# Kernel optimization log

Hardware: AMD Instinct MI355X
Metric: run time of the kernel (lower is better)

## Reference

```python
"""Hybrid decoder layer with parallel head groups (Hymba-style integration).

One RMSNorm'd input feeds ONE combined input projection whose columns are
partitioned between two token-mixer head groups:
  * group A: short gated convolution mixer (LFM2 / Hymba short-conv):
      y_A = B * conv_w3(C * x_A), depthwise causal width-3 conv over positions
  * group B: real-gated linear recurrent unit (Griffin RG-LRU):
      u = conv_w4(x_B) (causal depthwise), r_t, i_t from block-diagonal maps,
      a_t = sigmoid(L)^(8 r_t), h_t = a_t h_{t-1} + sqrt(1-a_t^2) (i_t u_t)
Each group also receives a SiLU gate path of its own width (Mamba-block style).
Group outputs are head-wise RMS-normalised with learned gains (Hymba's
per-branch norm + scale), multiplied by their SiLU gates, concatenated over
head groups and mapped by ONE output projection. Plain residual add, final RMSNorm.

Inputs:  x (BATCH, SEQ, D_MODEL) float32 plus parameters (see setup_inputs).
Output:  (BATCH, SEQ, D_MODEL) float32.
"""
import jax, jax.numpy as jnp
from jax import lax

D_MODEL = 1024
BATCH = 8
SEQ = 4096
DEPTH = 1

EXPAND = 2
D_MIX = EXPAND * D_MODEL
D_CONV = D_MIX // 2
D_LRU = D_MIX - D_CONV
N_CONV_HEADS = 8
N_LRU_HEADS = 16
LRU_HEAD_DIM = D_LRU // N_LRU_HEADS
SHORT_CONV_WIDTH = 3
LRU_CONV_WIDTH = 4
RG_LRU_C = 8.0
RMS_EPS = 1e-6
IN_COLS = 4 * D_CONV + 2 * D_LRU


def rms_norm(x, g):
    xf = x.astype(jnp.float32)
    xf = xf * lax.rsqrt(jnp.mean(xf * xf, axis=-1, keepdims=True) + RMS_EPS)
    return xf.astype(x.dtype) * g


def headwise_rms_norm(y, n_heads, g):
    b, s, d = y.shape
    yh = y.reshape(b, s, n_heads, d // n_heads).astype(jnp.float32)
    yh = yh * lax.rsqrt(jnp.mean(yh * yh, axis=-1, keepdims=True) + RMS_EPS)
    return yh.reshape(b, s, d).astype(y.dtype) * g


def causal_depthwise_conv(u, w):
    """u: (B, S, C); w: (K, C). out_t = sum_k w[k] * u_{t-(K-1)+k}."""
    k_width = w.shape[0]
    s = u.shape[1]
    up = jnp.pad(u, ((0, 0), (k_width - 1, 0), (0, 0)))
    out = up[:, 0:s, :] * w[0]
    for k in range(1, k_width):
        out = out + up[:, k:k + s, :] * w[k]
    return out


def short_conv_mixer(b_gate, c_gate, x_in, conv_w):
    return b_gate * causal_depthwise_conv(c_gate * x_in, conv_w)


def _lru_combine(left, right):
    a1, b1 = left
    a2, b2 = right
    return a1 * a2, a2 * b1 + b2


def rg_lru_mixer(x_in, conv_w, conv_b, w_a, b_a, w_i, b_i, lam):
    bsz, s, d = x_in.shape
    u = causal_depthwise_conv(x_in, conv_w) + conv_b
    uh = u.reshape(bsz, s, N_LRU_HEADS, LRU_HEAD_DIM)
    r = jax.nn.sigmoid(jnp.einsum('bshd,hde->bshe', uh, w_a).reshape(bsz, s, d) + b_a)
    i = jax.nn.sigmoid(jnp.einsum('bshd,hde->bshe', uh, w_i).reshape(bsz, s, d) + b_i)
    log_a = RG_LRU_C * r.astype(jnp.float32) * jax.nn.log_sigmoid(lam.astype(jnp.float32))
    a = jnp.exp(log_a)
    mult = jnp.sqrt(-jnp.expm1(2.0 * log_a))
    drive = mult * (i * u).astype(jnp.float32)
    _, h = lax.associative_scan(_lru_combine, (a, drive), axis=1)
    return h.astype(x_in.dtype)


def setup_inputs(seed: int = 0) -> dict:
    key = jax.random.key(seed)
    ks = jax.random.split(key, 16)
    f32 = jnp.float32
    x = jax.random.normal(ks[0], (BATCH, SEQ, D_MODEL), f32)
    ln_g = 1.0 + 0.02 * jax.random.normal(ks[1], (D_MODEL,), f32)
    w_in = jax.random.normal(ks[2], (D_MODEL, IN_COLS), f32) * D_MODEL ** -0.5
    conv_w = jax.random.normal(ks[3], (SHORT_CONV_WIDTH, D_CONV), f32) * SHORT_CONV_WIDTH ** -0.5
    lru_conv_w = jax.random.normal(ks[4], (LRU_CONV_WIDTH, D_LRU), f32) * LRU_CONV_WIDTH ** -0.5
    lru_conv_b = 0.02 * jax.random.normal(ks[5], (D_LRU,), f32)
    w_a = jax.random.normal(ks[6], (N_LRU_HEADS, LRU_HEAD_DIM, LRU_HEAD_DIM), f32) * LRU_HEAD_DIM ** -0.5
    b_a = 0.02 * jax.random.normal(ks[7], (D_LRU,), f32)
    w_i = jax.random.normal(ks[8], (N_LRU_HEADS, LRU_HEAD_DIM, LRU_HEAD_DIM), f32) * LRU_HEAD_DIM ** -0.5
    b_i = 0.02 * jax.random.normal(ks[9], (D_LRU,), f32)
    a_init = jax.random.uniform(ks[10], (D_LRU,), f32, minval=0.9, maxval=0.999)
    lam = jnp.log(a_init) - jnp.log1p(-a_init)
    conv_out_g = 1.0 + 0.02 * jax.random.normal(ks[11], (D_CONV,), f32)
    lru_out_g = 1.0 + 0.02 * jax.random.normal(ks[12], (D_LRU,), f32)
    w_out = jax.random.normal(ks[13], (D_MIX, D_MODEL), f32) * D_MIX ** -0.5
    final_g = 1.0 + 0.02 * jax.random.normal(ks[14], (D_MODEL,), f32)
    return {"x": x, "ln_g": ln_g, "w_in": w_in, "conv_w": conv_w,
            "lru_conv_w": lru_conv_w, "lru_conv_b": lru_conv_b,
            "w_a": w_a, "b_a": b_a, "w_i": w_i, "b_i": b_i, "lam": lam,
            "conv_out_g": conv_out_g, "lru_out_g": lru_out_g,
            "w_out": w_out, "final_g": final_g}


def reference(x, ln_g, w_in, conv_w, lru_conv_w, lru_conv_b, w_a, b_a, w_i, b_i,
              lam, conv_out_g, lru_out_g, w_out, final_g):
    h = x
    for _ in range(DEPTH):
        xn = rms_norm(h, ln_g)
        proj = jnp.einsum('bsd,de->bse', xn, w_in)
        splits = [D_CONV, 2 * D_CONV, 3 * D_CONV, 4 * D_CONV, 4 * D_CONV + D_LRU]
        b_gate, c_gate, x_conv, g_conv, x_lru, g_lru = jnp.split(proj, splits, axis=-1)
        y_conv = short_conv_mixer(b_gate, c_gate, x_conv, conv_w)
        y_conv = headwise_rms_norm(y_conv, N_CONV_HEADS, conv_out_g) * jax.nn.silu(g_conv)
        y_lru = rg_lru_mixer(x_lru, lru_conv_w, lru_conv_b, w_a, b_a, w_i, b_i, lam)
        y_lru = headwise_rms_norm(y_lru, N_LRU_HEADS, lru_out_g) * jax.nn.silu(g_lru)
        y = jnp.concatenate([y_conv, y_lru], axis=-1)
        h = h + jnp.einsum('bse,ed->bsd', y, w_out)
    return rms_norm(h, final_g)
```

## Files before the change

kernel.hip:

```cpp
#include <hip/hip_runtime.h>
#include <hip/hip_cooperative_groups.h>
#include <cstdio>
namespace cg = cooperative_groups;

#define LAS __attribute__((address_space(3)))
typedef unsigned short bf16_t;
typedef short bf16x8 __attribute__((ext_vector_type(8)));
typedef float f32x4 __attribute__((ext_vector_type(4)));
typedef float f32x16 __attribute__((ext_vector_type(16)));
typedef unsigned u32x4 __attribute__((ext_vector_type(4)));
typedef unsigned u32x2 __attribute__((ext_vector_type(2)));

constexpr int T_TOK = 32768, SEQ = 4096, DM = 1024, NPROJ = 6144, DMIX = 2048;
constexpr float RMS_EPS = 1e-6f;
constexpr int COL_B = 0, COL_C = 1024, COL_XC = 2048, COL_XL = 3072, COL_GC = 4096, COL_GL = 5120;
constexpr size_t MiB = 1u << 20;
constexpr size_t WS_CTL = 0, CTL_BYTES = 4096;
constexpr size_t WS_WIN = 2 * MiB;
constexpr size_t WS_WOUT = 14 * MiB;
constexpr size_t WS_WG = 18 * MiB;
constexpr size_t WS_SS = 20 * MiB;
constexpr size_t WS_XN = 32 * MiB;
constexpr size_t WS_PROJ = 96 * MiB;
constexpr size_t WS_END = 480 * MiB;
constexpr int LDS_BYTES = 147456;
constexpr int NTHREADS = 512;

struct Args { const float* in[15]; float* out; unsigned char* ws; };
enum { I_X = 0, I_LNG, I_WIN, I_CONVW, I_LCW, I_LCB, I_WA, I_BA, I_WI, I_BI, I_LAM, I_CG, I_LG, I_WOUT, I_FG };

__device__ __forceinline__ unsigned cvt_pk_bf16(float lo, float hi) { unsigned r; asm volatile("v_cvt_pk_bf16_f32 %0, %1, %2" : "=v"(r) : "v"(lo), "v"(hi)); return r; }
__device__ __forceinline__ float bf_lo(unsigned w) { return __uint_as_float(w << 16); }
__device__ __forceinline__ float bf_hi(unsigned w) { return __uint_as_float(w & 0xffff0000u); }
__device__ __forceinline__ float wave_sum(float v) {
#pragma unroll
    for (int o = 1; o < 64; o <<= 1) v += __shfl_xor(v, o);
    return v;
}
__device__ __forceinline__ float sigmoid_fast(float x) { return __builtin_amdgcn_rcpf(1.0f + __builtin_amdgcn_exp2f(-1.44269504f * x)); }
__device__ __forceinline__ void unpack8(const u32x4 v, float (&f)[8]) {
    f[0] = bf_lo(v.x); f[1] = bf_hi(v.x); f[2] = bf_lo(v.y); f[3] = bf_hi(v.y); f[4] = bf_lo(v.z); f[5] = bf_hi(v.z); f[6] = bf_lo(v.w); f[7] = bf_hi(v.w);
}

namespace pg8 {
constexpr int BM = 256, BK = 64, HALF = 128, HTB = HALF * BK * 2, STAGE_BYTES = 8 * HTB, NXCD = 8, WGM = 8;
__host__ __device__ __forceinline__ int lds_byte(int r, int c) { const int st = (r >> 4) * 2 + (c >> 5), rr = r & 15, cc = c & 31, ob = rr * 64 + cc * 2; return st * 1024 + (ob ^ (((ob >> 9) & 1) << 5)); }
__host__ __device__ __forceinline__ void stage_rc(int b, int& R, int& C) { const int st = b / 1024, sb = b % 1024, swz = sb ^ (((sb >> 9) & 1) << 5); R = (st >> 1) * 16 + swz / 64; C = (st & 1) * 32 + (swz % 64) / 2; }
__host__ __device__ __forceinline__ int perm32(int rho) { const int n = rho >> 4, i = rho & 15; return 8 * (i >> 2) + 4 * n + (i & 3); }

struct Unit { int pm, pn; };
struct Gemm { const bf16_t* A; const bf16_t* Bt; int M, N, K, lda; };

struct StaticOrder {
    int nM, nN, nwg, G, c;
    __device__ void init(int M, int N, int G_, int c_) { nM = M / BM; nN = N / BM; nwg = nM * nN; G = G_; c = c_; }
    __device__ bool next(int i, Unit& u) const {
        const long L = (long)i * G + c; if (L >= nwg) return false;
        int wgid = (int)L; { const int q = nwg / NXCD, r = nwg % NXCD, xcd = wgid % NXCD, off = wgid / NXCD; wgid = (xcd < r ? xcd * (q + 1) : r * (q + 1) + (xcd - r) * q) + off; }
        const int nig = WGM * nN, gid = wgid / nig, fm = gid * WGM, gsz = (nM - fm) < WGM ? (nM - fm) : WGM;
        u.pm = fm + ((wgid % nig) % gsz); u.pn = (wgid % nig) / gsz; return true;
    }
};

struct EpiBf16 {
    static constexpr bool PERM = true;
    bf16_t* O; int ldc;
    __device__ __forceinline__ void operator()(const f32x4 (&acc)[2][2][4][2], const Unit& u, int wr, int wc, int fr, int fq) const {
        const int row0 = u.pm * BM + wr * 64 + fr; const int col0 = u.pn * BM + wc * 32 + 8 * fq;
#pragma unroll
        for (int ai = 0; ai < 2; ++ai)
#pragma unroll
            for (int m = 0; m < 4; ++m) { bf16_t* rowp = O + (size_t)(row0 + ai * HALF + m * 16) * ldc + col0;
#pragma unroll
                for (int bj = 0; bj < 2; ++bj) { const f32x4 v0 = acc[ai][bj][m][0], v1 = acc[ai][bj][m][1];
                    u32x4 w; w.x = cvt_pk_bf16(v0[0], v0[1]); w.y = cvt_pk_bf16(v0[2], v0[3]); w.z = cvt_pk_bf16(v1[0], v1[1]); w.w = cvt_pk_bf16(v1[2], v1[3]);
                    *(u32x4*)(rowp + bj * HALF) = w; } }
    }
};
struct EpiResid {
    static constexpr bool PERM = false;
    const float* x; float* out; float* ss;
    __device__ __forceinline__ void operator()(const f32x4 (&acc)[2][2][4][2], const Unit& u, int wr, int wc, int fr, int fq) const {
        const int row0 = u.pm * BM + wr * 64 + fr, col0 = u.pn * BM + wc * 32 + 4 * fq;
#pragma unroll
        for (int ai = 0; ai < 2; ++ai)
#pragma unroll
            for (int m = 0; m < 4; ++m) { const int row = row0 + ai * HALF + m * 16; const size_t off = (size_t)row * DM + col0; float s = 0.f;
#pragma unroll
                for (int bj = 0; bj < 2; ++bj)
#pragma unroll
                    for (int n = 0; n < 2; ++n) { const f32x4 xv = *(const f32x4*)(x + off + bj * HALF + n * 16); const f32x4 o = xv + acc[ai][bj][m][n];
                        *(f32x4*)(out + off + bj * HALF + n * 16) = o; s += (o[0] * o[0] + o[1] * o[1]) + (o[2] * o[2] + o[3] * o[3]); }
                s += __shfl_xor(s, 16); s += __shfl_xor(s, 32);
                if (fq == 0) ss[(size_t)row * 16 + u.pn * 4 + wc] = s; }
    }
};

template <class Epi>
__device__ __forceinline__ void gemm_phase(LAS unsigned char* lds, const Gemm g, const StaticOrder& S, const Epi& E) {
    const int tid = threadIdx.x, wid = __builtin_amdgcn_readfirstlane(tid >> 6), lane = tid & 63, wr = wid >> 2, wc = wid & 3, fr = lane & 15, fq = lane >> 4;
    const int K = g.K, nt = K / BK, lda = g.lda;
    unsigned voffA[2], voffB[2];
#pragma unroll
    for (int i = 0; i < 2; ++i) { int R, C; stage_rc(tid * 16 + i * 8192, R, C); const int Rb = Epi::PERM ? ((R & ~31) + perm32(R & 31)) : R;
        voffA[i] = (unsigned)(R * lda + C) * 2u; voffB[i] = (unsigned)(Rb * K + C) * 2u; }
    const size_t kstep = (size_t)(BK * 2);
    const size_t hstepA = (size_t)HALF * lda * 2, hstepB = (size_t)HALF * K * 2;
    const size_t tstepA = 2 * hstepA, tstepB = 2 * hstepB;
    const unsigned ldsw = (unsigned)wid * 1024u;
// ... 113 lines not shown
    f32x4 gv[4];
#pragma unroll
    for (int j = 0; j < 4; ++j) gv[j] = ((const f32x4*)a.in[I_LNG])[lane + 64 * j];
    for (int m = gw; m < T_TOK; m += NGW) {
        const f32x4* xr = (const f32x4*)(x + (size_t)m * DM) + lane;
        f32x4 v[4]; float s = 0.f;
#pragma unroll
        for (int j = 0; j < 4; ++j) { v[j] = xr[64 * j]; s += (v[j].x * v[j].x + v[j].y * v[j].y) + (v[j].z * v[j].z + v[j].w * v[j].w); }
        const float rstd = 1.0f / sqrtf(wave_sum(s) * (1.f / DM) + RMS_EPS);
        u32x2* o8 = (u32x2*)(xn + (size_t)m * DM) + lane;
#pragma unroll
        for (int j = 0; j < 4; ++j) { u32x2 w; w.x = cvt_pk_bf16(v[j].x * rstd * gv[j].x, v[j].y * rstd * gv[j].y); w.y = cvt_pk_bf16(v[j].z * rstd * gv[j].z, v[j].w * rstd * gv[j].w); o8[64 * j] = w; }
    }
}

__device__ __forceinline__ void conv_item(const Args& a, bf16_t* proj, int item, int wave, int lane) {
    const int q = lane >> 4, c8 = lane & 15, ch0 = wave * 128 + c8 * 8;
    float w0[8], w1[8], w2[8], gn[8];
    { const float* cw = a.in[I_CONVW] + ch0; const float* cg_ = a.in[I_CG] + ch0;
#pragma unroll
      for (int j = 0; j < 8; ++j) { w0[j] = cw[j]; w1[j] = cw[1024 + j]; w2[j] = cw[2048 + j]; gn[j] = cg_[j]; } }
    const int tok0 = item * 64 + q * 16;
    bf16_t* base = proj + (size_t)tok0 * NPROJ + ch0;
    float p2[8], p1[8];
    if ((tok0 & (SEQ - 1)) == 0) {
#pragma unroll
        for (int j = 0; j < 8; ++j) { p2[j] = 0.f; p1[j] = 0.f; }
    } else {
        const u32x4 c2 = *(const u32x4*)(base - 2 * NPROJ + COL_C), x2 = *(const u32x4*)(base - 2 * NPROJ + COL_XC);
        const u32x4 c1 = *(const u32x4*)(base - 1 * NPROJ + COL_C), x1 = *(const u32x4*)(base - 1 * NPROJ + COL_XC);
        float fc[8], fx[8];
        unpack8(c2, fc); unpack8(x2, fx);
#pragma unroll
        for (int j = 0; j < 8; ++j) p2[j] = fc[j] * fx[j];
        unpack8(c1, fc); unpack8(x1, fx);
#pragma unroll
        for (int j = 0; j < 8; ++j) p1[j] = fc[j] * fx[j];
    }
#pragma unroll 4
    for (int i = 0; i < 16; ++i) {
        bf16_t* rp = base + (size_t)i * NPROJ;
        const u32x4 vb = *(const u32x4*)(rp + COL_B), vc = *(const u32x4*)(rp + COL_C), vx = *(const u32x4*)(rp + COL_XC), vg = *(const u32x4*)(rp + COL_GC);
        float fb[8], fc[8], fx[8], fg[8], y[8];
        unpack8(vb, fb); unpack8(vc, fc); unpack8(vx, fx); unpack8(vg, fg);
        float ss = 0.f;
#pragma unroll
        for (int j = 0; j < 8; ++j) { const float cx = fc[j] * fx[j]; const float cv = w0[j] * p2[j] + w1[j] * p1[j] + w2[j] * cx; y[j] = fb[j] * cv; ss += y[j] * y[j]; p2[j] = p1[j]; p1[j] = cx; }
        ss += __shfl_xor(ss, 1); ss += __shfl_xor(ss, 2); ss += __shfl_xor(ss, 4); ss += __shfl_xor(ss, 8);
        const float rstd = 1.0f / sqrtf(ss * (1.f / 128.f) + RMS_EPS);
        float o[8];
#pragma unroll
        for (int j = 0; j < 8; ++j) o[j] = y[j] * rstd * gn[j] * (fg[j] * sigmoid_fast(fg[j]));
        u32x4 w; w.x = cvt_pk_bf16(o[0], o[1]); w.y = cvt_pk_bf16(o[2], o[3]); w.z = cvt_pk_bf16(o[4], o[5]); w.w = cvt_pk_bf16(o[6], o[7]);
        *(u32x4*)(rp + COL_GC) = w;
    }
}

constexpr int L_GW = 0;
constexpr int L_CW = 18432;
constexpr int L_AGG = 20992;
constexpr int L_WT = 29184;
constexpr int WT_BYTES = 8704;
static_assert(L_WT + 8 * WT_BYTES <= 131072, "lds");

__device__ __forceinline__ void lru_item(const Args& a, bf16_t* proj, LAS unsigned char* lds, int b, int h, int tid, int wave, int lane) {
    {
        const bf16_t* wg = (const bf16_t*)(a.ws + WS_WG);
        for (int i = tid; i < 1024; i += NTHREADS) { const int mat = i >> 9, e = (i >> 3) & 63, c = i & 7;
            const u32x4 v = *(const u32x4*)(wg + mat * 65536 + h * 4096 + e * 64 + c * 8);
            *(LAS u32x4*)(lds + L_GW + mat * 9216 + e * 144 + c * 16) = v; }
        LAS float* cw = (LAS float*)(lds + L_CW);
        if (tid < 256) cw[tid] = a.in[I_LCW][(tid >> 6) * 1024 + h * 64 + (tid & 63)];
        else if (tid < 320) { const int c = tid - 256, gc = h * 64 + c;
            cw[256 + c] = a.in[I_LCB][gc]; cw[320 + c] = a.in[I_BA][gc]; cw[384 + c] = a.in[I_BI][gc];
            const float lam = a.in[I_LAM][gc];
            const float logsig = (lam >= 0.f) ? -log1pf(expf(-lam)) : (lam - log1pf(expf(lam)));
            cw[448 + c] = 8.0f * logsig * 1.44269504f;
            cw[512 + c] = a.in[I_LG][gc]; }
    }
    __syncthreads();
// ... 3 lines not shown
    bf16x8 I0, I1;
    {
        u32x4 t0 = (u32x4){0u, 0u, 0u, 0u}, t1 = t0;
        const int j0 = r - 8 * hh, j1 = r - 16 - 8 * hh;
#pragma unroll
        for (int d = 0; d < 4; ++d) {
            t0[d] = (j0 == 2 * d) ? 0x00003F80u : ((j0 == 2 * d + 1) ? 0x3F800000u : 0u);
            t1[d] = (j1 == 2 * d) ? 0x00003F80u : ((j1 == 2 * d + 1) ? 0x3F800000u : 0u);
        }
        I0 = __builtin_bit_cast(bf16x8, t0); I1 = __builtin_bit_cast(bf16x8, t1);
    }
    float ba[2], bi[2], cf[2];
#pragma unroll
    for (int n = 0; n < 2; ++n) { ba[n] = cw[320 + 32 * n + r]; bi[n] = cw[384 + 32 * n + r]; cf[n] = cw[448 + 32 * n + r]; }
    float carry[2] = {0.f, 0.f};

    const bf16_t* xl_base = proj + (size_t)b * SEQ * NPROJ + COL_XL + h * 64;
    bf16_t* gl_base = proj + (size_t)b * SEQ * NPROJ + COL_GL + h * 64;
    u32x4 xr[5];
#define LOAD_X(seg_) do { const int s0_ = (seg_) * 256 + wave * 32; _Pragma("unroll") for (int i = 0; i < 5; ++i) { const int idx = lane + 64 * i, row = idx >> 3, c = idx & 7; const int s = s0_ - 3 + row; \
        xr[i] = (u32x4){0u, 0u, 0u, 0u}; if (idx < 280 && s >= 0) xr[i] = *(const u32x4*)(xl_base + (size_t)s * NPROJ + c * 8); } } while (0)
    LOAD_X(0);
    for (int seg = 0; seg < 16; ++seg) {
        const int s0 = seg * 256 + wave * 32;
#pragma unroll
        for (int i = 0; i < 5; ++i) { const int idx = lane + 64 * i, row = idx >> 3, c = idx & 7; if (idx < 280) *(LAS u32x4*)(wt + row * 144 + c * 16) = xr[i]; }
        if (seg + 1 < 16) LOAD_X(seg + 1);
        asm volatile("s_waitcnt lgkmcnt(0)" ::: "memory");
        bf16x8 Af[4];
#pragma unroll
        for (int s = 0; s < 4; ++s) {
            const int c0 = 16 * s + 8 * hh;
            float u8[8];
            { const f32x4 b0 = *(LAS const f32x4*)(cw + 256 + c0), b1 = *(LAS const f32x4*)(cw + 256 + c0 + 4);
              u8[0] = b0[0]; u8[1] = b0[1]; u8[2] = b0[2]; u8[3] = b0[3]; u8[4] = b1[0]; u8[5] = b1[1]; u8[6] = b1[2]; u8[7] = b1[3]; }
#pragma unroll
            for (int k = 0; k < 4; ++k) {
                const u32x4 xv = *(LAS const u32x4*)(wt + (r + k) * 144 + c0 * 2);
                const f32x4 wv0 = *(LAS const f32x4*)(cw + k * 64 + c0), wv1 = *(LAS const f32x4*)(cw + k * 64 + c0 + 4);
                float fx[8]; unpack8(xv, fx);
                u8[0] += wv0[0] * fx[0]; u8[1] += wv0[1] * fx[1]; u8[2] += wv0[2] * fx[2]; u8[3] += wv0[3] * fx[3];
                u8[4] += wv1[0] * fx[4]; u8[5] += wv1[1] * fx[5]; u8[6] += wv1[2] * fx[6]; u8[7] += wv1[3] * fx[7];
            }
            u32x4 pk; pk.x = cvt_pk_bf16(u8[0], u8[1]); pk.y = cvt_pk_bf16(u8[2], u8[3]); pk.z = cvt_pk_bf16(u8[4], u8[5]); pk.w = cvt_pk_bf16(u8[6], u8[7]);
            Af[s] = __builtin_bit_cast(bf16x8, pk);
        }
        u32x4 gl[4];
#pragma unroll
        for (int n = 0; n < 2; ++n) {
            float hl[16], pc[16];
            f32x16 accR, accI, accU;
#pragma unroll
            for (int j = 0; j < 16; ++j) { accR[j] = 0.f; accI[j] = 0.f; accU[j] = 0.f; }
#pragma unroll
            for (int s = 0; s < 4; ++s) {
                const bf16x8 Ba = *(LAS const bf16x8*)(lds + L_GW + (32 * n + r) * 144 + (16 * s + 8 * hh) * 2);
                const bf16x8 Bi = *(LAS const bf16x8*)(lds + L_GW + 9216 + (32 * n + r) * 144 + (16 * s + 8 * hh) * 2);
                accR = __builtin_amdgcn_mfma_f32_32x32x16_bf16(Af[s], Ba, accR, 0, 0, 0);
                accI = __builtin_amdgcn_mfma_f32_32x32x16_bf16(Af[s], Bi, accI, 0, 0, 0);
            }
            accU = __builtin_amdgcn_mfma_f32_32x32x16_bf16(Af[2 * n], I0, accU, 0, 0, 0);
            accU = __builtin_amdgcn_mfma_f32_32x32x16_bf16(Af[2 * n + 1], I1, accU, 0, 0, 0);
            float cp = 1.f, ch = 0.f;
#pragma unroll
            for (int g = 0; g < 4; ++g) {
                float P = 1.f, H = 0.f;
#pragma unroll
                for (int i = 0; i < 4; ++i) { const int j = 4 * g + i;
                    const float rr = sigmoid_fast(accR[j] + ba[n]);
                    const float ii = sigmoid_fast(accI[j] + bi[n]);
                    const float l2 = rr * cf[n];
                    const float aa = __builtin_amdgcn_exp2f(l2);
                    const float t = l2 * 1.38629436f;
                    const float em_small = -t * (1.0f + t * (0.5f + t * (0.16666667f + t * 0.041666667f)));
                    const float one_m = (t > -0.0625f) ? em_small : (1.0f - aa * aa);
                    const float dd = __builtin_amdgcn_sqrtf(one_m) * ii * accU[j];
                    H = aa * H + dd; P = P * aa; hl[j] = H; pc[j] = P; }
                const float oP = __shfl_xor(P, 32), oH = __shfl_xor(H, 32);
                const float A1 = hh ? oP : P, H1 = hh ? oH : H, A2 = hh ? P : oP, H2 = hh ? H : oH;
                const float cp1 = cp * A1, ch1 = A1 * ch + H1;
                const float inP = hh ? cp1 : cp, inH = hh ? ch1 : ch;
#pragma unroll
                for (int i = 0; i < 4; ++i) { const int j = 4 * g + i; hl[j] += pc[j] * inH; pc[j] *= inP; }
                cp = cp1 * A2; ch = A2 * ch1 + H2;
            }
            typedef float f32x2 __attribute__((ext_vector_type(2)));
            if (hh == 0) *(LAS f32x2*)(lds + L_AGG + ((n * 8 + wave) * 64 + 32 * n + r) * 8) = (f32x2){cp, ch};
            if (n == 1) {
#pragma unroll
                for (int i = 0; i < 4; ++i) { const int tok = (lane >> 3) + 8 * i, c = lane & 7; gl[i] = *(const u32x4*)(gl_base + (size_t)(s0 + tok) * NPROJ + c * 8); }
            }
            __syncthreads();
            float c = carry[n], cin = 0.f;
#pragma unroll
            for (int w = 0; w < 8; ++w) {
                const f32x2 ag = *(LAS const f32x2*)(lds + L_AGG + ((n * 8 + w) * 64 + 32 * n + r) * 8);
                cin = (w == wave) ? c : cin; c = ag.x * c + ag.y; }
            carry[n] = c;
#pragma unroll
            for (int j = 0; j < 16; ++j) { const int row = (j & 3) + 8 * (j >> 2) + 4 * hh;
                *(LAS float*)(wt + row * 272 + (32 * n + r) * 4) = hl[j] + pc[j] * cin; }
        }
        asm volatile("s_waitcnt lgkmcnt(0)" ::: "memory");
#pragma unroll
        for (int i = 0; i < 4; ++i) {
            const int tok = (lane >> 3) + 8 * i, c = lane & 7;
            const f32x4 h0 = *(LAS const f32x4*)(wt + tok * 272 + c * 32), h1 = *(LAS const f32x4*)(wt + tok * 272 + c * 32 + 16);
            const f32x4 g0 = *(LAS const f32x4*)(cw + 512 + c * 8), g1 = *(LAS const f32x4*)(cw + 512 + c * 8 + 4);
            float ss = (h0[0] * h0[0] + h0[1] * h0[1]) + (h0[2] * h0[2] + h0[3] * h0[3]) + (h1[0] * h1[0] + h1[1] * h1[1]) + (h1[2] * h1[2] + h1[3] * h1[3]);
            ss += __shfl_xor(ss, 1); ss += __shfl_xor(ss, 2); ss += __shfl_xor(ss, 4);
            const float rstd = 1.0f / sqrtf(ss * (1.f / 64.f) + RMS_EPS);
            float fg[8]; unpack8(gl[i], fg);
            float o[8];
            o[0] = h0[0] * rstd * g0[0]; o[1] = h0[1] * rstd * g0[1]; o[2] = h0[2] * rstd * g0[2]; o[3] = h0[3] * rstd * g0[3];
            o[4] = h1[0] * rstd * g1[0]; o[5] = h1[1] * rstd * g1[1]; o[6] = h1[2] * rstd * g1[2]; o[7] = h1[3] * rstd * g1[3];
#pragma unroll
            for (int j = 0; j < 8; ++j) o[j] *= fg[j] * sigmoid_fast(fg[j]);
            u32x4 w; w.x = cvt_pk_bf16(o[0], o[1]); w.y = cvt_pk_bf16(o[2], o[3]); w.z = cvt_pk_bf16(o[4], o[5]); w.w = cvt_pk_bf16(o[6], o[7]);
            *(u32x4*)(gl_base + (size_t)(s0 + tok) * NPROJ + c * 8) = w;
        }
        asm volatile("s_waitcnt lgkmcnt(0)" ::: "memory");
    }
    __syncthreads();
}

__device__ __forceinline__ void phase4(const Args& a, int wave, int lane) {
    const int gw = blockIdx.x * 8 + wave, NGW = gridDim.x * 8;
    const float* ss = (const float*)(a.ws + WS_SS);
    f32x4 gv[4];
#pragma unroll
    for (int j = 0; j < 4; ++j) gv[j] = ((const f32x4*)a.in[I_FG])[lane + 64 * j];
    for (int m = gw; m < T_TOK; m += NGW) {
        float s = (lane < 16) ? ss[(size_t)m * 16 + lane] : 0.f;
        s += __shfl_xor(s, 1); s += __shfl_xor(s, 2); s += __shfl_xor(s, 4); s += __shfl_xor(s, 8);
        s = __shfl(s, 0);
        const float rstd = 1.0f / sqrtf(s * (1.f / DM) + RMS_EPS);
        f32x4* o = (f32x4*)(a.out + (size_t)m * DM) + lane;
#pragma unroll
        for (int j = 0; j < 4; ++j) { f32x4 v = o[64 * j]; v = v * rstd * gv[j]; o[64 * j] = v; }
    }
}

__global__ void __launch_bounds__(NTHREADS, 2) hymba_fwd(Args a) {
    extern __shared__ __attribute__((aligned(16))) unsigned char lds_raw[];
    LAS unsigned char* lds = (LAS unsigned char*)lds_raw;
    cg::grid_group grid = cg::this_grid();
    const int tid = threadIdx.x, lane = tid & 63, wave = __builtin_amdgcn_readfirstlane(tid >> 6);
    bf16_t* proj = (bf16_t*)(a.ws + WS_PROJ);

    phase0(a, lds, wave, lane);
    grid.sync();
    {
        pg8::Gemm g{(const bf16_t*)(a.ws + WS_XN), (const bf16_t*)(a.ws + WS_WIN), T_TOK, NPROJ, DM, DM};
        pg8::StaticOrder S; S.init(T_TOK, NPROJ, (int)gridDim.x, (int)blockIdx.x);
        pg8::EpiBf16 E{proj, NPROJ};
        pg8::gemm_phase<pg8::EpiBf16>(lds, g, S, E);
    }
    grid.sync();
    {
        for (int it = blockIdx.x; it < 128; it += gridDim.x) lru_item(a, proj, lds, it >> 4, it & 15, tid, wave, lane);
        unsigned* qctr = (unsigned*)(a.ws + WS_CTL);
        LAS unsigned* qs = (LAS unsigned*)(lds + 131072);
        for (;;) {
            if (tid == 0) qs[0] = atomicAdd(qctr, 1u);
            __syncthreads();
            const unsigned it = qs[0];
            __syncthreads();
            if (it >= (unsigned)(T_TOK / 64)) break;
            conv_item(a, proj, (int)it, wave, lane);
        }
    }
    grid.sync();
    {
        pg8::Gemm g{proj + COL_GC, (const bf16_t*)(a.ws + WS_WOUT), T_TOK, DM, DMIX, NPROJ};
        pg8::StaticOrder S; S.init(T_TOK, DM, (int)gridDim.x, (int)blockIdx.x);
        pg8::EpiResid E{a.in[I_X], a.out, (float*)(a.ws + WS_SS)};
        pg8::gemm_phase<pg8::EpiResid>(lds, g, S, E);
    }
    grid.sync();
    phase4(a, wave, lane);
}

extern "C" void kernel_launch(void* const* d_in, const int* in_sizes, int n_in, void* d_out, int out_size, void* d_ws, size_t ws_size, hipStream_t stream) {
    static int grid = 0;
    if (grid == 0) {
        if (n_in != 15 || out_size != T_TOK * DM || ws_size < WS_END) { fprintf(stderr, "kernel_launch: unexpected shapes (n_in %d out %d ws %zu)\n", n_in, out_size, ws_size); grid = -1; return; }
        int dev = 0, cus = 0, per_cu = 0;
        hipGetDevice(&dev);
        hipDeviceGetAttribute(&cus, hipDeviceAttributeMultiprocessorCount, dev);
        if (hipFuncSetAttribute((const void*)hymba_fwd, hipFuncAttributeMaxDynamicSharedMemorySize, LDS_BYTES) != hipSuccess) { fprintf(stderr, "kernel_launch: hipFuncSetAttribute failed\n"); grid = -1; return; }
        if (hipOccupancyMaxActiveBlocksPerMultiprocessor(&per_cu, (const void*)hymba_fwd, NTHREADS, LDS_BYTES) != hipSuccess || per_cu < 1) { fprintf(stderr, "kernel_launch: occupancy query says %d\n", per_cu); per_cu = 1; }
        (void)hipGetLastError();
        grid = cus;
        if (grid > 256) grid = 256;
    }
    if (grid < 0) return;
    hipMemsetAsync((char*)d_ws + WS_CTL, 0, CTL_BYTES, stream);
    Args a{};
    for (int i = 0; i < 15; ++i) a.in[i] = (const float*)d_in[i];
    a.out = (float*)d_out; a.ws = (unsigned char*)d_ws;
    void* args[] = {&a};
    hipError_t e = hipLaunchCooperativeKernel((const void*)hymba_fwd, dim3(grid), dim3(NTHREADS), args, LDS_BYTES, stream);
    if (e != hipSuccess) fprintf(stderr, "kernel_launch: cooperative launch failed: %s (grid %d)\n", hipGetErrorString(e), grid);
}
```

Measured before the change: 914.6 us.

## Replace grid syncs with XCD-hierarchical barrier, fuse final norm, split LRU chains

```diff
diff --git a/kernel.hip b/kernel.hip
--- a/kernel.hip
+++ b/kernel.hip
@@ -15,18 +15,37 @@
 constexpr float RMS_EPS = 1e-6f;
 constexpr int COL_B = 0, COL_C = 1024, COL_XC = 2048, COL_XL = 3072, COL_GC = 4096, COL_GL = 5120;
 constexpr size_t MiB = 1u << 20;
-constexpr size_t WS_CTL = 0, CTL_BYTES = 4096;
+constexpr size_t WS_CTL = 0, CTL_BYTES = 65536;
 constexpr size_t WS_WIN = 2 * MiB;
 constexpr size_t WS_WOUT = 14 * MiB;
 constexpr size_t WS_WG = 18 * MiB;
 constexpr size_t WS_SS = 20 * MiB;
+constexpr size_t WS_AGG = 22 * MiB;
 constexpr size_t WS_XN = 32 * MiB;
 constexpr size_t WS_PROJ = 96 * MiB;
 constexpr size_t WS_END = 480 * MiB;
 constexpr int LDS_BYTES = 147456;
 constexpr int NTHREADS = 512;
-
-struct Args { const float* in[15]; float* out; unsigned char* ws; };
+#ifndef REP0
+#define REP0 1
+#endif
+#ifndef REP1
+#define REP1 1
+#endif
+#ifndef REP3
+#define REP3 1
+#endif
+#ifndef GL_EARLY
+#define GL_EARLY 0
+#endif
+#ifndef REPLRU
+#define REPLRU 1
+#endif
+#ifndef REPCONV
+#define REPCONV 1
+#endif
+
+struct Args { const float* in[15]; float* out; unsigned char* ws; int nrep_lru, nrep_conv; };
 enum { I_X = 0, I_LNG, I_WIN, I_CONVW, I_LCW, I_LCB, I_WA, I_BA, I_WI, I_BI, I_LAM, I_CG, I_LG, I_WOUT, I_FG };
 
 __device__ __forceinline__ unsigned cvt_pk_bf16(float lo, float hi) { unsigned r; asm volatile("v_cvt_pk_bf16_f32 %0, %1, %2" : "=v"(r) : "v"(lo), "v"(hi)); return r; }
@@ -40,6 +59,68 @@
 __device__ __forceinline__ float sigmoid_fast(float x) { return __builtin_amdgcn_rcpf(1.0f + __builtin_amdgcn_exp2f(-1.44269504f * x)); }
 __device__ __forceinline__ void unpack8(const u32x4 v, float (&f)[8]) {
     f[0] = bf_lo(v.x); f[1] = bf_hi(v.x); f[2] = bf_lo(v.y); f[3] = bf_hi(v.y); f[4] = bf_lo(v.z); f[5] = bf_hi(v.z); f[6] = bf_lo(v.w); f[7] = bf_hi(v.w);
+}
+
+
+#define XB_TMO      128
+#define XB_XCNT(j)  (256  + 64 * (j))
+#define XB_XSUB(j)  (1280 + 64 * (j))
+#define XB_XGEN(j)  (2304 + 64 * (j))
+#define XB_TOP      3328
+#define XB_TOPGEN   3392
+#define XCD_BAR_WORDS 3456
+#define XB_SPIN_CAP (1u << 20)
+__device__ __forceinline__ unsigned xb_ld(unsigned* p)              { return __hip_atomic_load(p, __ATOMIC_RELAXED, __HIP_MEMORY_SCOPE_AGENT); }
+__device__ __forceinline__ unsigned xb_add(unsigned* p, unsigned v) { return __hip_atomic_fetch_add(p, v, __ATOMIC_RELAXED, __HIP_MEMORY_SCOPE_AGENT); }
+__device__ __forceinline__ unsigned xb_xcc_id() { return (unsigned)__builtin_amdgcn_s_getreg((3 << 11) | 20) & 0xFu; }
+#define XB_SPIN(cond, bar) do { unsigned _sp = 0; while (cond) { __builtin_amdgcn_s_sleep(1); \
+    if ((++_sp & 255u) == 0u) { if (xb_ld(&(bar)[XB_TMO])) break; if (_sp > XB_SPIN_CAP) { atomicAdd(&(bar)[XB_TMO], 1u); break; } } } } while (0)
+struct XcdBarrier { unsigned* bar; unsigned x; volatile LAS unsigned* st; };
+__device__ __forceinline__ XcdBarrier xcd_barrier_post(unsigned* bar, volatile LAS unsigned* st) {
+    XcdBarrier b; b.bar = bar; b.x = xb_xcc_id(); b.st = st;
+    if (threadIdx.x == 0) (void)xb_add(&bar[XB_XCNT(b.x)], 1u);
+    return b;
+}
+__device__ __forceinline__ void xcd_barrier_complete(unsigned* bar, unsigned x, unsigned& nloc, unsigned& nx) {
+    const unsigned G = gridDim.x * gridDim.y * gridDim.z;
+    unsigned sum, cnt, mine, sp = 0u;
+    for (;;) {
+        sum = 0u; cnt = 0u; mine = 0u;
+#pragma unroll
+        for (unsigned j = 0; j < 16; ++j) { const unsigned c = xb_ld(&bar[XB_XCNT(j)]); sum += c; cnt += (c > 0u) ? 1u : 0u; mine = (j == x) ? c : mine; }
+        if (sum == G) break;
+        __builtin_amdgcn_s_sleep(1);
+        if ((++sp & 255u) == 0u) { if (xb_ld(&bar[XB_TMO])) break; if (sp > XB_SPIN_CAP) { atomicAdd(&bar[XB_TMO], 1u); break; } }
+    }
+    nloc = mine > 0u ? mine : 1u; nx = cnt > 0u ? cnt : 1u;
+}
+__device__ __forceinline__ void xcd_barrier(const XcdBarrier& b) {
+    asm volatile("s_waitcnt vmcnt(0)" ::: "memory");
+    __syncthreads();
+    if (threadIdx.x == 0) {
+        unsigned* bar = b.bar;
+        __builtin_amdgcn_s_waitcnt(0);
+        unsigned nloc = b.st[0], nx = b.st[1];
+        if (nloc == 0u) { xcd_barrier_complete(bar, b.x, nloc, nx); b.st[0] = nloc; b.st[1] = nx; }
+        const unsigned old = xb_add(&bar[XB_XSUB(b.x)], 1u);
+        const unsigned gen = old / nloc;
+        if (old + 1u == (gen + 1u) * nloc) {
+            __builtin_amdgcn_fence(__ATOMIC_RELEASE, "agent");
+            asm volatile("s_waitcnt vmcnt(0)" ::: "memory");
+            const unsigned og = xb_add(&bar[XB_TOP], 1u);
+            const unsigned tg = og / nx;
+            if (og + 1u == (tg + 1u) * nx) xb_add(&bar[XB_TOPGEN], 1u);
+            else XB_SPIN(xb_ld(&bar[XB_TOPGEN]) == tg, bar);
+            __builtin_amdgcn_fence(__ATOMIC_ACQUIRE, "agent");
+            xb_add(&bar[XB_XGEN(b.x)], 1u);
+            asm volatile("s_waitcnt vmcnt(0)" ::: "memory");
+        } else {
+            XB_SPIN(xb_ld(&bar[XB_XGEN(b.x)]) == gen, bar);
+            __builtin_amdgcn_fence(__ATOMIC_ACQUIRE, "agent");
+            asm volatile("s_waitcnt vmcnt(0)" ::: "memory");
+        }
+    }
+    __syncthreads();
 }
 
 namespace pg8 {
@@ -65,7 +146,7 @@
 struct EpiBf16 {
     static constexpr bool PERM = true;
     bf16_t* O; int ldc;
-    __device__ __forceinline__ void operator()(const f32x4 (&acc)[2][2][4][2], const Unit& u, int wr, int wc, int fr, int fq) const {
+    __device__ __forceinline__ void operator()(f32x4 (&acc)[2][2][4][2], const Unit& u, int wr, int wc, int fr, int fq) const {
         const int row0 = u.pm * BM + wr * 64 + fr; const int col0 = u.pn * BM + wc * 32 + 8 * fq;
 #pragma unroll
         for (int ai = 0; ai < 2; ++ai)
@@ -77,10 +158,10 @@
                     *(u32x4*)(rowp + bj * HALF) = w; } }
     }
 };
-struct EpiResid {
+struct EpiResidNorm {
     static constexpr bool PERM = false;
-    const float* x; float* out; float* ss;
-    __device__ __forceinline__ void operator()(const f32x4 (&acc)[2][2][4][2], const Unit& u, int wr, int wc, int fr, int fq) const {
+    const float* x; float* out; unsigned* ss; unsigned* cnt; const float* fg;
+    __device__ __forceinline__ void operator()(f32x4 (&acc)[2][2][4][2], const Unit& u, int wr, int wc, int fr, int fq) const {
         const int row0 = u.pm * BM + wr * 64 + fr, col0 = u.pn * BM + wc * 32 + 4 * fq;
 #pragma unroll
         for (int ai = 0; ai < 2; ++ai)
@@ -90,9 +171,30 @@
                 for (int bj = 0; bj < 2; ++bj)
 #pragma unroll
                     for (int n = 0; n < 2; ++n) { const f32x4 xv = *(const f32x4*)(x + off + bj * HALF + n * 16); const f32x4 o = xv + acc[ai][bj][m][n];
-                        *(f32x4*)(out + off + bj * HALF + n * 16) = o; s += (o[0] * o[0] + o[1] * o[1]) + (o[2] * o[2] + o[3] * o[3]); }
+                        acc[ai][bj][m][n] = o; s += (o[0] * o[0] + o[1] * o[1]) + (o[2] * o[2] + o[3] * o[3]); }
                 s += __shfl_xor(s, 16); s += __shfl_xor(s, 32);
-                if (fq == 0) ss[(size_t)row * 16 + u.pn * 4 + wc] = s; }
+                if (fq == 0) __hip_atomic_store(ss + (size_t)row * 16 + u.pn * 4 + wc, __float_as_uint(s), __ATOMIC_RELAXED, __HIP_MEMORY_SCOPE_AGENT); }
+        asm volatile("s_waitcnt vmcnt(0)" ::: "memory");
+        unsigned* c = cnt + (u.pm * 2 + wr) * 32;
+        if ((threadIdx.x & 63) == 0) __hip_atomic_fetch_add(c, 1u, __ATOMIC_RELAXED, __HIP_MEMORY_SCOPE_AGENT);
+        { unsigned spins = 0;
+          while ((unsigned)__builtin_amdgcn_readfirstlane(__hip_atomic_load(c, __ATOMIC_RELAXED, __HIP_MEMORY_SCOPE_AGENT)) < 16u) { __builtin_amdgcn_s_sleep(2); if (++spins > (1u << 22)) break; } }
+        __builtin_amdgcn_fence(__ATOMIC_ACQUIRE, "agent");
+        asm volatile("s_waitcnt vmcnt(0)" ::: "memory");
+#pragma unroll
+        for (int ai = 0; ai < 2; ++ai)
+#pragma unroll
+            for (int m = 0; m < 4; ++m) { const int row = row0 + ai * HALF + m * 16; const size_t off = (size_t)row * DM + col0;
+                const unsigned long long* sp = (const unsigned long long*)(ss + (size_t)row * 16 + fq * 4);
+                const unsigned long long p0 = __hip_atomic_load(sp, __ATOMIC_RELAXED, __HIP_MEMORY_SCOPE_AGENT), p1 = __hip_atomic_load(sp + 1, __ATOMIC_RELAXED, __HIP_MEMORY_SCOPE_AGENT);
+                float t = (__uint_as_float((unsigned)p0) + __uint_as_float((unsigned)(p0 >> 32))) + (__uint_as_float((unsigned)p1) + __uint_as_float((unsigned)(p1 >> 32)));
+                t += __shfl_xor(t, 16); t += __shfl_xor(t, 32);
+                const float rstd = 1.0f / sqrtf(t * (1.f / DM) + RMS_EPS);
+#pragma unroll
+                for (int bj = 0; bj < 2; ++bj)
+#pragma unroll
+                    for (int n = 0; n < 2; ++n) { const f32x4 gv = *(const f32x4*)(fg + col0 + bj * HALF + n * 16);
+                        *(f32x4*)(out + off + bj * HALF + n * 16) = acc[ai][bj][m][n] * rstd * gv; } }
     }
 };
 
@@ -236,7 +338,8 @@
     }
 }
 
-__device__ __forceinline__ void conv_item(const Args& a, bf16_t* proj, int item, int wave, int lane) {
+#define DPP_ADD(v, ctrl) ((v) + __uint_as_float(__builtin_amdgcn_update_dpp(0, __float_as_uint(v), (ctrl), 0xF, 0xF, false)))
+__device__ __forceinline__ void conv_item(const Args& a, bf16_t* proj, bf16_t* obase, int ostride, int item, int wave, int lane) {
     const int q = lane >> 4, c8 = lane & 15, ch0 = wave * 128 + c8 * 8;
     float w0[8], w1[8], w2[8], gn[8];
     { const float* cw = a.in[I_CONVW] + ch0; const float* cg_ = a.in[I_CG] + ch0;
@@ -259,22 +362,32 @@
 #pragma unroll
         for (int j = 0; j < 8; ++j) p1[j] = fc[j] * fx[j];
     }
-#pragma unroll 4
-    for (int i = 0; i < 16; ++i) {
-        bf16_t* rp = base + (size_t)i * NPROJ;
-        const u32x4 vb = *(const u32x4*)(rp + COL_B), vc = *(const u32x4*)(rp + COL_C), vx = *(const u32x4*)(rp + COL_XC), vg = *(const u32x4*)(rp + COL_GC);
-        float fb[8], fc[8], fx[8], fg[8], y[8];
-        unpack8(vb, fb); unpack8(vc, fc); unpack8(vx, fx); unpack8(vg, fg);
-        float ss = 0.f;
-#pragma unroll
-        for (int j = 0; j < 8; ++j) { const float cx = fc[j] * fx[j]; const float cv = w0[j] * p2[j] + w1[j] * p1[j] + w2[j] * cx; y[j] = fb[j] * cv; ss += y[j] * y[j]; p2[j] = p1[j]; p1[j] = cx; }
-        ss += __shfl_xor(ss, 1); ss += __shfl_xor(ss, 2); ss += __shfl_xor(ss, 4); ss += __shfl_xor(ss, 8);
-        const float rstd = 1.0f / sqrtf(ss * (1.f / 128.f) + RMS_EPS);
-        float o[8];
-#pragma unroll
-        for (int j = 0; j < 8; ++j) o[j] = y[j] * rstd * gn[j] * (fg[j] * sigmoid_fast(fg[j]));
-        u32x4 w; w.x = cvt_pk_bf16(o[0], o[1]); w.y = cvt_pk_bf16(o[2], o[3]); w.z = cvt_pk_bf16(o[4], o[5]); w.w = cvt_pk_bf16(o[6], o[7]);
-        *(u32x4*)(rp + COL_GC) = w;
+    u32x4 nb[2], nc[2], nx[2], ng[2];
+#pragma unroll
+    for (int k = 0; k < 2; ++k) { const bf16_t* rp = base + (size_t)k * NPROJ; nb[k] = *(const u32x4*)(rp + COL_B); nc[k] = *(const u32x4*)(rp + COL_C); nx[k] = *(const u32x4*)(rp + COL_XC); ng[k] = *(const u32x4*)(rp + COL_GC); }
+    for (int i = 0; i < 16; i += 2) {
+        u32x4 vb[2], vc[2], vx[2], vg[2];
+#pragma unroll
+        for (int k = 0; k < 2; ++k) { vb[k] = nb[k]; vc[k] = nc[k]; vx[k] = nx[k]; vg[k] = ng[k]; }
+        if (i + 2 < 16) {
+#pragma unroll
+            for (int k = 0; k < 2; ++k) { const bf16_t* rp = base + (size_t)(i + 2 + k) * NPROJ; nb[k] = *(const u32x4*)(rp + COL_B); nc[k] = *(const u32x4*)(rp + COL_C); nx[k] = *(const u32x4*)(rp + COL_XC); ng[k] = *(const u32x4*)(rp + COL_GC); }
+        }
+#pragma unroll
+        for (int k = 0; k < 2; ++k) {
+            float fb[8], fc[8], fx[8], fg[8], y[8];
+            unpack8(vb[k], fb); unpack8(vc[k], fc); unpack8(vx[k], fx); unpack8(vg[k], fg);
+            float ss = 0.f;
+#pragma unroll
+            for (int j = 0; j < 8; ++j) { const float cx = fc[j] * fx[j]; const float cv = w0[j] * p2[j] + w1[j] * p1[j] + w2[j] * cx; y[j] = fb[j] * cv; ss += y[j] * y[j]; p2[j] = p1[j]; p1[j] = cx; }
+            ss = DPP_ADD(ss, 0xB1); ss = DPP_ADD(ss, 0x4E); ss = DPP_ADD(ss, 0x141); ss = DPP_ADD(ss, 0x140);
+            const float rstd = __builtin_amdgcn_rsqf(ss * (1.f / 128.f) + RMS_EPS);
+            float o[8];
+#pragma unroll
+            for (int j = 0; j < 8; ++j) o[j] = y[j] * rstd * gn[j] * (fg[j] * sigmoid_fast(fg[j]));
+            u32x4 w; w.x = cvt_pk_bf16(o[0], o[1]); w.y = cvt_pk_bf16(o[2], o[3]); w.z = cvt_pk_bf16(o[4], o[5]); w.w = cvt_pk_bf16(o[6], o[7]);
+            *(u32x4*)(obase + (size_t)(tok0 + i + k) * ostride + ch0) = w;
+        }
     }
 }
 
@@ -284,8 +397,10 @@
 constexpr int L_WT = 29184;
 constexpr int WT_BYTES = 8704;
 static_assert(L_WT + 8 * WT_BYTES <= 131072, "lds");
-
-__device__ __forceinline__ void lru_item(const Args& a, bf16_t* proj, LAS unsigned char* lds, int b, int h, int tid, int wave, int lane) {
+typedef float f32x2 __attribute__((ext_vector_type(2)));
+
+__device__ __forceinline__ void lru_item(const Args& a, bf16_t* proj, bf16_t* obase, int ostride, LAS unsigned char* lds, int chain, int part, int nsplit, int tid, int wave, int lane) {
+    const int b = chain >> 4, h = chain & 15;
     {
         const bf16_t* wg = (const bf16_t*)(a.ws + WS_WG);
         for (int i = tid; i < 1024; i += NTHREADS) { const int mat = i >> 9, e = (i >> 3) & 63, c = i & 7;
@@ -319,18 +434,25 @@
 #pragma unroll
     for (int n = 0; n < 2; ++n) { ba[n] = cw[320 + 32 * n + r]; bi[n] = cw[384 + 32 * n + r]; cf[n] = cw[448 + 32 * n + r]; }
     float carry[2] = {0.f, 0.f};
+    unsigned* flags = (unsigned*)(a.ws + WS_CTL + 4096) + chain * 16;
+    unsigned long long* aggg = (unsigned long long*)(a.ws + WS_AGG) + (size_t)chain * 16 * 64;
 
     const bf16_t* xl_base = proj + (size_t)b * SEQ * NPROJ + COL_XL + h * 64;
     bf16_t* gl_base = proj + (size_t)b * SEQ * NPROJ + COL_GL + h * 64;
     u32x4 xr[5];
 #define LOAD_X(seg_) do { const int s0_ = (seg_) * 256 + wave * 32; _Pragma("unroll") for (int i = 0; i < 5; ++i) { const int idx = lane + 64 * i, row = idx >> 3, c = idx & 7; const int s = s0_ - 3 + row; \
         xr[i] = (u32x4){0u, 0u, 0u, 0u}; if (idx < 280 && s >= 0) xr[i] = *(const u32x4*)(xl_base + (size_t)s * NPROJ + c * 8); } } while (0)
-    LOAD_X(0);
-    for (int seg = 0; seg < 16; ++seg) {
+    LOAD_X(part);
+    for (int seg = part; seg < 16; seg += nsplit) {
         const int s0 = seg * 256 + wave * 32;
 #pragma unroll
         for (int i = 0; i < 5; ++i) { const int idx = lane + 64 * i, row = idx >> 3, c = idx & 7; if (idx < 280) *(LAS u32x4*)(wt + row * 144 + c * 16) = xr[i]; }
-        if (seg + 1 < 16) LOAD_X(seg + 1);
+        if (seg + nsplit < 16) LOAD_X(seg + nsplit);
+        u32x4 gl[4];
+#define LOAD_GL() do { _Pragma("unroll") for (int i = 0; i < 4; ++i) { const int tok = (lane >> 3) + 8 * i, c = lane & 7; gl[i] = *(const u32x4*)(gl_base + (size_t)(s0 + tok) * NPROJ + c * 8); } } while (0)
+#if GL_EARLY
+        LOAD_GL();
+#endif
         asm volatile("s_waitcnt lgkmcnt(0)" ::: "memory");
         bf16x8 Af[4];
 #pragma unroll
@@ -350,7 +472,6 @@
             u32x4 pk; pk.x = cvt_pk_bf16(u8[0], u8[1]); pk.y = cvt_pk_bf16(u8[2], u8[3]); pk.z = cvt_pk_bf16(u8[4], u8[5]); pk.w = cvt_pk_bf16(u8[6], u8[7]);
             Af[s] = __builtin_bit_cast(bf16x8, pk);
         }
-        u32x4 gl[4];
 #pragma unroll
         for (int n = 0; n < 2; ++n) {
             float hl[16], pc[16];
@@ -366,7 +487,7 @@
             }
             accU = __builtin_amdgcn_mfma_f32_32x32x16_bf16(Af[2 * n], I0, accU, 0, 0, 0);
             accU = __builtin_amdgcn_mfma_f32_32x32x16_bf16(Af[2 * n + 1], I1, accU, 0, 0, 0);
-            float cp = 1.f, ch = 0.f;
+            float gP[4], gH[4];
 #pragma unroll
             for (int g = 0; g < 4; ++g) {
                 float P = 1.f, H = 0.f;
@@ -381,7 +502,15 @@
                     const float one_m = (t > -0.0625f) ? em_small : (1.0f - aa * aa);
                     const float dd = __builtin_amdgcn_sqrtf(one_m) * ii * accU[j];
                     H = aa * H + dd; P = P * aa; hl[j] = H; pc[j] = P; }
-                const float oP = __shfl_xor(P, 32), oH = __shfl_xor(H, 32);
+                gP[g] = P; gH[g] = H;
+            }
+            float cp = 1.f, ch = 0.f;
+#pragma unroll
+            for (int g = 0; g < 4; ++g) {
+                const auto sp = __builtin_amdgcn_permlane32_swap(__float_as_uint(gP[g]), __float_as_uint(gP[g]), false, false);
+                const auto sh = __builtin_amdgcn_permlane32_swap(__float_as_uint(gH[g]), __float_as_uint(gH[g]), false, false);
+                const float oP = __uint_as_float(hh ? sp[0] : sp[1]), oH = __uint_as_float(hh ? sh[0] : sh[1]);
+                const float P = gP[g], H = gH[g];
                 const float A1 = hh ? oP : P, H1 = hh ? oH : H, A2 = hh ? P : oP, H2 = hh ? H : oH;
                 const float cp1 = cp * A1, ch1 = A1 * ch + H1;
                 const float inP = hh ? cp1 : cp, inH = hh ? ch1 : ch;
@@ -389,22 +518,37 @@
                 for (int i = 0; i < 4; ++i) { const int j = 4 * g + i; hl[j] += pc[j] * inH; pc[j] *= inP; }
                 cp = cp1 * A2; ch = A2 * ch1 + H2;
             }
-            typedef float f32x2 __attribute__((ext_vector_type(2)));
             if (hh == 0) *(LAS f32x2*)(lds + L_AGG + ((n * 8 + wave) * 64 + 32 * n + r) * 8) = (f32x2){cp, ch};
-            if (n == 1) {
-#pragma unroll
-                for (int i = 0; i < 4; ++i) { const int tok = (lane >> 3) + 8 * i, c = lane & 7; gl[i] = *(const u32x4*)(gl_base + (size_t)(s0 + tok) * NPROJ + c * 8); }
+#if !GL_EARLY
+            if (n == 1) LOAD_GL();
+#endif
+            if (n == 0 && nsplit > 1 && seg > 0 && wave == 0) {
+                unsigned spins = 0;
+                while (__builtin_amdgcn_readfirstlane(__hip_atomic_load(flags + (seg - 1), __ATOMIC_RELAXED, __HIP_MEMORY_SCOPE_AGENT)) == 0u) { __builtin_amdgcn_s_sleep(2); if (++spins > (1u << 22)) break; }
+                __builtin_amdgcn_fence(__ATOMIC_ACQUIRE, "agent");
+                asm volatile("s_waitcnt vmcnt(0)" ::: "memory");
             }
             __syncthreads();
-            float c = carry[n], cin = 0.f;
+            float c = carry[n];
+            if (nsplit > 1 && seg > 0) {
+                const unsigned long long pw = __hip_atomic_load(aggg + (size_t)(seg - 1) * 64 + n * 32 + r, __ATOMIC_RELAXED, __HIP_MEMORY_SCOPE_AGENT);
+                c = __uint_as_float((unsigned)pw) * c + __uint_as_float((unsigned)(pw >> 32));
+            }
+            float cin = 0.f, iP = 1.f, iH = 0.f;
 #pragma unroll
             for (int w = 0; w < 8; ++w) {
                 const f32x2 ag = *(LAS const f32x2*)(lds + L_AGG + ((n * 8 + w) * 64 + 32 * n + r) * 8);
-                cin = (w == wave) ? c : cin; c = ag.x * c + ag.y; }
+                cin = (w == wave) ? c : cin; c = ag.x * c + ag.y; iH = ag.x * iH + ag.y; iP *= ag.x; }
             carry[n] = c;
+            if (nsplit > 1 && wave == 0 && hh == 0)
+                __hip_atomic_store(aggg + (size_t)seg * 64 + n * 32 + r, ((unsigned long long)__float_as_uint(iH) << 32) | __float_as_uint(iP), __ATOMIC_RELAXED, __HIP_MEMORY_SCOPE_AGENT);
 #pragma unroll
             for (int j = 0; j < 16; ++j) { const int row = (j & 3) + 8 * (j >> 2) + 4 * hh;
                 *(LAS float*)(wt + row * 272 + (32 * n + r) * 4) = hl[j] + pc[j] * cin; }
+        }
+        if (nsplit > 1 && wave == 0) {
+            asm volatile("s_waitcnt vmcnt(0)" ::: "memory");
+            if (lane == 0) __hip_atomic_store(flags + seg, 1u, __ATOMIC_RELAXED, __HIP_MEMORY_SCOPE_AGENT);
         }
         asm volatile("s_waitcnt lgkmcnt(0)" ::: "memory");
 #pragma unroll
@@ -413,8 +557,8 @@
             const f32x4 h0 = *(LAS const f32x4*)(wt + tok * 272 + c * 32), h1 = *(LAS const f32x4*)(wt + tok * 272 + c * 32 + 16);
             const f32x4 g0 = *(LAS const f32x4*)(cw + 512 + c * 8), g1 = *(LAS const f32x4*)(cw + 512 + c * 8 + 4);
             float ss = (h0[0] * h0[0] + h0[1] * h0[1]) + (h0[2] * h0[2] + h0[3] * h0[3]) + (h1[0] * h1[0] + h1[1] * h1[1]) + (h1[2] * h1[2] + h1[3] * h1[3]);
-            ss += __shfl_xor(ss, 1); ss += __shfl_xor(ss, 2); ss += __shfl_xor(ss, 4);
-            const float rstd = 1.0f / sqrtf(ss * (1.f / 64.f) + RMS_EPS);
+            ss = DPP_ADD(ss, 0xB1); ss = DPP_ADD(ss, 0x4E); ss = DPP_ADD(ss, 0x141);
+            const float rstd = __builtin_amdgcn_rsqf(ss * (1.f / 64.f) + RMS_EPS);
             float fg[8]; unpack8(gl[i], fg);
             float o[8];
             o[0] = h0[0] * rstd * g0[0]; o[1] = h0[1] * rstd * g0[1]; o[2] = h0[2] * rstd * g0[2]; o[3] = h0[3] * rstd * g0[3];
@@ -422,68 +566,77 @@
 #pragma unroll
             for (int j = 0; j < 8; ++j) o[j] *= fg[j] * sigmoid_fast(fg[j]);
             u32x4 w; w.x = cvt_pk_bf16(o[0], o[1]); w.y = cvt_pk_bf16(o[2], o[3]); w.z = cvt_pk_bf16(o[4], o[5]); w.w = cvt_pk_bf16(o[6], o[7]);
-            *(u32x4*)(gl_base + (size_t)(s0 + tok) * NPROJ + c * 8) = w;
+            *(u32x4*)(obase + (size_t)(b * SEQ + s0 + tok) * ostride + h * 64 + c * 8) = w;
         }
         asm volatile("s_waitcnt lgkmcnt(0)" ::: "memory");
     }
+#undef LOAD_X
     __syncthreads();
-}
-
-__device__ __forceinline__ void phase4(const Args& a, int wave, int lane) {
-    const int gw = blockIdx.x * 8 + wave, NGW = gridDim.x * 8;
-    const float* ss = (const float*)(a.ws + WS_SS);
-    f32x4 gv[4];
-#pragma unroll
-    for (int j = 0; j < 4; ++j) gv[j] = ((const f32x4*)a.in[I_FG])[lane + 64 * j];
-    for (int m = gw; m < T_TOK; m += NGW) {
-        float s = (lane < 16) ? ss[(size_t)m * 16 + lane] : 0.f;
-        s += __shfl_xor(s, 1); s += __shfl_xor(s, 2); s += __shfl_xor(s, 4); s += __shfl_xor(s, 8);
-        s = __shfl(s, 0);
-        const float rstd = 1.0f / sqrtf(s * (1.f / DM) + RMS_EPS);
-        f32x4* o = (f32x4*)(a.out + (size_t)m * DM) + lane;
-#pragma unroll
-        for (int j = 0; j < 4; ++j) { f32x4 v = o[64 * j]; v = v * rstd * gv[j]; o[64 * j] = v; }
-    }
 }
 
 __global__ void __launch_bounds__(NTHREADS, 2) hymba_fwd(Args a) {
     extern __shared__ __attribute__((aligned(16))) unsigned char lds_raw[];
     LAS unsigned char* lds = (LAS unsigned char*)lds_raw;
     cg::grid_group grid = cg::this_grid();
+    if (gridDim.y == 0x7fffu) grid.sync();
+    volatile LAS unsigned* bst = (volatile LAS unsigned*)(lds + 131072 + 64);
+    if (threadIdx.x == 0) { bst[0] = 0u; bst[1] = 0u; }
+    __syncthreads();
+    const XcdBarrier bar = xcd_barrier_post((unsigned*)(a.ws + WS_CTL + 32768), bst);
     const int tid = threadIdx.x, lane = tid & 63, wave = __builtin_amdgcn_readfirstlane(tid >> 6);
     bf16_t* proj = (bf16_t*)(a.ws + WS_PROJ);
 
+#pragma unroll
+    for (int rep = 0; rep < REP0; ++rep) {
+#ifndef SKIP_P0
     phase0(a, lds, wave, lane);
-    grid.sync();
-    {
+#endif
+
+    xcd_barrier(bar); }
+#pragma unroll
+    for (int rep = 0; rep < REP1; ++rep) {
         pg8::Gemm g{(const bf16_t*)(a.ws + WS_XN), (const bf16_t*)(a.ws + WS_WIN), T_TOK, NPROJ, DM, DM};
         pg8::StaticOrder S; S.init(T_TOK, NPROJ, (int)gridDim.x, (int)blockIdx.x);
         pg8::EpiBf16 E{proj, NPROJ};
+#ifndef SKIP_G1
         pg8::gemm_phase<pg8::EpiBf16>(lds, g, S, E);
-    }
-    grid.sync();
+#endif
+    xcd_barrier(bar); }
     {
-        for (int it = blockIdx.x; it < 128; it += gridDim.x) lru_item(a, proj, lds, it >> 4, it & 15, tid, wave, lane);
-        unsigned* qctr = (unsigned*)(a.ws + WS_CTL);
+        bf16_t* xn_scratch = (bf16_t*)(a.ws + WS_XN);
+        for (int rep = 0; rep < a.nrep_lru; ++rep) {
+            bf16_t* ob = (rep + 1 < a.nrep_lru) ? xn_scratch : proj + COL_GL; const int os = (rep + 1 < a.nrep_lru) ? DM : NPROJ;
+#ifndef SKIP_LRU
+            if (gridDim.x >= 256) { if (blockIdx.x < 256) lru_item(a, proj, ob, os, lds, (int)blockIdx.x >> 1, (int)blockIdx.x & 1, 2, tid, wave, lane); }
+            else for (int it = blockIdx.x; it < 128; it += gridDim.x) lru_item(a, proj, ob, os, lds, it, 0, 1, tid, wave, lane);
+#endif
+        }
         LAS unsigned* qs = (LAS unsigned*)(lds + 131072);
-        for (;;) {
-            if (tid == 0) qs[0] = atomicAdd(qctr, 1u);
-            __syncthreads();
-            const unsigned it = qs[0];
-            __syncthreads();
-            if (it >= (unsigned)(T_TOK / 64)) break;
-            conv_item(a, proj, (int)it, wave, lane);
-        }
-    }
-    grid.sync();
-    {
+        for (int rep = 0; rep < a.nrep_conv; ++rep) {
+            bf16_t* ob = (rep + 1 < a.nrep_conv) ? xn_scratch : proj + COL_GC; const int os = (rep + 1 < a.nrep_conv) ? DM : NPROJ;
+            unsigned* qctr = (unsigned*)(a.ws + WS_CTL) + rep;
+            for (;;) {
+                if (tid == 0) qs[0] = atomicAdd(qctr, 1u);
+                __syncthreads();
+                const unsigned it = qs[0];
+                __syncthreads();
+                if (it >= (unsigned)(T_TOK / 64)) break;
+#ifndef SKIP_CONV
+                conv_item(a, proj, ob, os, (int)it, wave, lane);
+#endif
+            }
+        }
+    }
+    xcd_barrier(bar);
+#pragma unroll
+    for (int rep = 0; rep < REP3; ++rep) {
         pg8::Gemm g{proj + COL_GC, (const bf16_t*)(a.ws + WS_WOUT), T_TOK, DM, DMIX, NPROJ};
         pg8::StaticOrder S; S.init(T_TOK, DM, (int)gridDim.x, (int)blockIdx.x);
-        pg8::EpiResid E{a.in[I_X], a.out, (float*)(a.ws + WS_SS)};
-        pg8::gemm_phase<pg8::EpiResid>(lds, g, S, E);
-    }
-    grid.sync();
-    phase4(a, wave, lane);
+        pg8::EpiResidNorm E{a.in[I_X], a.out, (unsigned*)(a.ws + WS_SS), (unsigned*)(a.ws + WS_CTL + 16384) + rep * 0, a.in[I_FG]};
+#ifndef SKIP_G2
+        pg8::gemm_phase<pg8::EpiResidNorm>(lds, g, S, E);
+#endif
+    }
 }
 
 extern "C" void kernel_launch(void* const* d_in, const int* in_sizes, int n_in, void* d_out, int out_size, void* d_ws, size_t ws_size, hipStream_t stream) {
@@ -497,13 +650,13 @@
         if (hipOccupancyMaxActiveBlocksPerMultiprocessor(&per_cu, (const void*)hymba_fwd, NTHREADS, LDS_BYTES) != hipSuccess || per_cu < 1) { fprintf(stderr, "kernel_launch: occupancy query says %d\n", per_cu); per_cu = 1; }
         (void)hipGetLastError();
         grid = cus;
-        if (grid > 256) grid = 256;
+        if (grid != 256) { fprintf(stderr, "kernel_launch: built for a 256-CU device (got %d)\n", cus); grid = -1; return; }
     }
     if (grid < 0) return;
     hipMemsetAsync((char*)d_ws + WS_CTL, 0, CTL_BYTES, stream);
     Args a{};
     for (int i = 0; i < 15; ++i) a.in[i] = (const float*)d_in[i];
-    a.out = (float*)d_out; a.ws = (unsigned char*)d_ws;
+    a.out = (float*)d_out; a.ws = (unsigned char*)d_ws; a.nrep_lru = REPLRU; a.nrep_conv = REPCONV;
     void* args[] = {&a};
     hipError_t e = hipLaunchCooperativeKernel((const void*)hymba_fwd, dim3(grid), dim3(NTHREADS), args, LDS_BYTES, stream);
     if (e != hipSuccess) fprintf(stderr, "kernel_launch: cooperative launch failed: %s (grid %d)\n", hipGetErrorString(e), grid);
```

After: 827.0 us. -9.6%, faster.
